# Kernel optimization log

Hardware: AMD Instinct MI355X
Metric: run time of the kernel (lower is better)

The kernel has to match this reference:

```python
import math
import jax, jax.numpy as jnp
from jax import lax
import numpy as np

D_MODEL = 1024
BATCH = 8
SEQ = 2048
DEPTH = 1

NSA_HEADS = 8
NSA_GROUPS = 2
NSA_HPG = NSA_HEADS // NSA_GROUPS
HEAD_DIM = 64
NSA_DIM = NSA_HEADS * HEAD_DIM
NSA_KV_DIM = NSA_GROUPS * HEAD_DIM
CMP_BLOCK = 32
CMP_STRIDE = 16
CMP_HIDDEN = 256
SEL_BLOCK = 64
SEL_TOPN = 16
WINDOW = 512
Q_BLOCK = 128
SEL_Q_BLOCK = 32
FORCE_BONUS = 1.0e4
ATTN_SCALE = HEAD_DIM ** -0.5
RWKV_HEADS = 8
RWKV_HEAD_DIM = 64
RWKV_DIM = RWKV_HEADS * RWKV_HEAD_DIM
LORA_W = 64
LORA_A = 64
LORA_G = 128
RWKV_GN_EPS = 64e-5
N_BUCKETS = 32
MAX_DISTANCE = 128
PEER_HEADS = 8
N_KEYS = 128
N_EXPERTS = N_KEYS * N_KEYS
PEER_KEY_DIM = 128
PEER_HALF = PEER_KEY_DIM // 2
PEER_TOPK = 16
PEER_TOKEN_BLOCK = 128
ALPHA = (2.0 * DEPTH) ** 0.25
BETA = (8.0 * DEPTH) ** -0.25
LN_EPS = 1e-5
NEG = -1e30
RWKV_COLS = 3 * RWKV_DIM + LORA_W + LORA_A + LORA_G
IN_SIZES = (NSA_DIM,) + (NSA_KV_DIM,) * 6 + (3 * NSA_HEADS, RWKV_COLS, 2 * D_MODEL)
D_IN = int(sum(IN_SIZES))
IN_SPLITS = tuple(int(c) for c in np.cumsum(IN_SIZES)[:-1])
RWKV_SPLITS = tuple(int(c) for c in np.cumsum((RWKV_DIM, RWKV_DIM, RWKV_DIM, LORA_W, LORA_A, LORA_G))[:-1])


def _layer_norm(x, g, b):
    xf = x.astype(jnp.float32)
    mu = xf.mean(-1, keepdims=True)
    var = jnp.square(xf - mu).mean(-1, keepdims=True)
    return ((xf - mu) * lax.rsqrt(var + LN_EPS) * g + b).astype(x.dtype)


def _t5_bucket(dist):
    max_exact = N_BUCKETS // 2
    d = jnp.maximum(dist, 0)
    large = max_exact + (jnp.log(jnp.maximum(d, 1).astype(jnp.float32) / max_exact)
                         / math.log(MAX_DISTANCE / max_exact) * (N_BUCKETS - max_exact)).astype(jnp.int32)
    large = jnp.minimum(large, N_BUCKETS - 1)
    return jnp.where(d < max_exact, d, large)


def _masked_softmax(logits, mask):
    p = jax.nn.softmax(jnp.where(mask, logits.astype(jnp.float32), NEG), axis=-1)
    return jnp.where(mask, p, 0.0)


def _compress(kv, pos, w1, b1, w2, b2):
    B, S, G, D = kv.shape
    c = kv.reshape(B, S // CMP_STRIDE, CMP_STRIDE, G, D)
    blocks = jnp.concatenate([c[:, :-1], c[:, 1:]], axis=2) + pos[None, None, :, None, :]
    nc = blocks.shape[1]
    flat = blocks.transpose(0, 1, 3, 2, 4).reshape(B, nc, G, CMP_BLOCK * D)
    return jax.nn.gelu(flat @ w1 + b1) @ w2 + b2


def _nsa_compressed(qg, kc, vc, rel_bias):
    S = qg.shape[1]
    nc = kc.shape[1]
    t = jnp.arange(S)
    blk_end = jnp.arange(nc) * CMP_STRIDE + CMP_BLOCK - 1
    dist = t[:, None] - blk_end[None, :]
    mask = dist >= 0
    bias = rel_bias[_t5_bucket(dist)].reshape(S, nc, NSA_GROUPS, NSA_HPG).transpose(2, 3, 0, 1)
    logits = jnp.einsum('bsghd,bcgd->bghsc', qg, kc).astype(jnp.float32) * ATTN_SCALE + bias
    p = _masked_softmax(logits, mask)
    out = jnp.einsum('bghsc,bcgd->bsghd', p.astype(vc.dtype), vc)
    return out, p


def _selection_indices(p_cmp, S):
    nc = p_cmp.shape[-1]
    nsb = S // SEL_BLOCK
    c0 = jnp.arange(nc) * CMP_STRIDE
    s0 = jnp.arange(nsb) * SEL_BLOCK
    overlap = jnp.clip(jnp.minimum(c0[:, None] + CMP_BLOCK, s0[None, :] + SEL_BLOCK)
                       - jnp.maximum(c0[:, None], s0[None, :]), 0, None).astype(jnp.float32) / CMP_BLOCK
    imp = jnp.einsum('bghsc,cj->bgsj', p_cmp, overlap)
    t = jnp.arange(S)
    cur = t // SEL_BLOCK
    j = jnp.arange(nsb)
    forced = (j[None, :] == 0) | (j[None, :] == cur[:, None]) | (j[None, :] == cur[:, None] - 1)
    future = j[None, :] > cur[:, None]
    score = jnp.where(future, NEG, imp + jnp.where(forced, FORCE_BONUS, 0.0))
    n_sel = min(SEL_TOPN, nsb)
    _, idx = lax.top_k(score, n_sel)
    ok = idx <= cur[None, None, :, None]
    return idx, ok


def _nsa_selected(qg, k, v, idx, ok, rel_bias):
    B, S, G, HPG, D = qg.shape
    nsb = S // SEL_BLOCK
    n_sel = idx.shape[-1]
    kb = k.reshape(B, nsb, SEL_BLOCK, G, D).transpose(0, 3, 1, 2, 4)
    vb = v.reshape(B, nsb, SEL_BLOCK, G, D).transpose(0, 3, 1, 2, 4)
    nq = S // SEL_Q_BLOCK
    q_c = qg.reshape(B, nq, SEL_Q_BLOCK, G, HPG, D).transpose(1, 0, 2, 3, 4, 5)
    idx_c = idx.reshape(B, G, nq, SEL_Q_BLOCK, n_sel).transpose(2, 0, 1, 3, 4)
    ok_c = ok.reshape(B, G, nq, SEL_Q_BLOCK, n_sel).transpose(2, 0, 1, 3, 4)
    t_c = jnp.arange(S).reshape(nq, SEL_Q_BLOCK)
    bi = jnp.arange(B)[:, None, None, None]
    gi = jnp.arange(G)[None, :, None, None]
    gi5 = jnp.arange(G)[None, :, None, None, None]
    tbl = rel_bias.reshape(N_BUCKETS, G, HPG)

    def block(args):
        qb, ib, okb, tb = args
        kg = kb[bi, gi, ib]
        vg = vb[bi, gi, ib]
        pos = ib[..., None] * SEL_BLOCK + jnp.arange(SEL_BLOCK)
        dist = tb[None, None, :, None, None] - pos
        mask = (okb[..., None] & (dist >= 0)).reshape(B, G, 1, SEL_Q_BLOCK, n_sel * SEL_BLOCK)
        bias = tbl[_t5_bucket(dist), gi5].transpose(0, 1, 5, 2, 3, 4)
        logits = jnp.einsum('bqghd,bgqnsd->bghqns', qb, kg).astype(jnp.float32) * ATTN_SCALE + bias
        p = _masked_softmax(logits.reshape(B, G, HPG, SEL_Q_BLOCK, n_sel * SEL_BLOCK), mask)
        return jnp.einsum('bghqn,bgqnd->bqghd', p.astype(vg.dtype),
                          vg.reshape(B, G, SEL_Q_BLOCK, n_sel * SEL_BLOCK, D))

    out = lax.map(block, (q_c, idx_c, ok_c, t_c))
    return out.transpose(1, 0, 2, 3, 4, 5).reshape(B, S, G, HPG, D)


def _nsa_window(qg, k, v, rel_bias):
    B, S, G, HPG, D = qg.shape
    nq = S // Q_BLOCK
    span = WINDOW + Q_BLOCK
    kp = jnp.pad(k, ((0, 0), (WINDOW, 0), (0, 0), (0, 0)))
    vp = jnp.pad(v, ((0, 0), (WINDOW, 0), (0, 0), (0, 0)))
    q_c = qg.reshape(B, nq, Q_BLOCK, G, HPG, D).transpose(1, 0, 2, 3, 4, 5)
    tq = jnp.arange(Q_BLOCK)
    sk = jnp.arange(span) - WINDOW
    dist = tq[:, None] - sk[None, :]
    band = (dist >= 0) & (dist < WINDOW)
    bias = rel_bias[_t5_bucket(dist)].reshape(Q_BLOCK, span, G, HPG).transpose(2, 3, 0, 1)

    def block(args):
        i, qb = args
        start = i * Q_BLOCK
        kb = lax.dynamic_slice_in_dim(kp, start, span, axis=1)
        vb = lax.dynamic_slice_in_dim(vp, start, span, axis=1)
        mask = band & ((start + sk) >= 0)[None, :]
        logits = jnp.einsum('bqghd,bkgd->bghqk', qb, kb).astype(jnp.float32) * ATTN_SCALE + bias
        p = _masked_softmax(logits, mask)
        return jnp.einsum('bghqk,bkgd->bqghd', p.astype(vb.dtype), vb)

    out = lax.map(block, (jnp.arange(nq), q_c))
    return out.transpose(1, 0, 2, 3, 4, 5).reshape(B, S, G, HPG, D)


def _nsa(q, k_cmp, v_cmp, k_slc, v_slc, k_win, v_win, gate_logit, rel_bias,
         cmp_pos, cmp_w1, cmp_b1, cmp_w2, cmp_b2):
    B, S, _ = q.shape
    qg = q.reshape(B, S, NSA_GROUPS, NSA_HPG, HEAD_DIM)
    kvs = lambda z: z.reshape(B, S, NSA_GROUPS, HEAD_DIM)
    kc = _compress(kvs(k_cmp), cmp_pos[0], cmp_w1[0], cmp_b1[0], cmp_w2[0], cmp_b2[0])
    vc = _compress(kvs(v_cmp), cmp_pos[1], cmp_w1[1], cmp_b1[1], cmp_w2[1], cmp_b2[1])
    o_cmp, p_cmp = _nsa_compressed(qg, kc, vc, rel_bias)
    idx, ok = _selection_indices(p_cmp, S)
    o_slc = _nsa_selected(qg, kvs(k_slc), kvs(v_slc), idx, ok, rel_bias)
    o_win = _nsa_window(qg, kvs(k_win), kvs(v_win), rel_bias)
    g = jax.nn.sigmoid(gate_logit).reshape(B, S, NSA_GROUPS, NSA_HPG, 3)
    o = g[..., 0:1] * o_cmp + g[..., 1:2] * o_slc + g[..., 2:3] * o_win
    return o.reshape(B, S, NSA_DIM)


def _rwkv7(r, k, v, w_lo, a_lo, g_lo, w0, w2, a0, a2, g2, k_k, k_a, r_k, lnx_g, lnx_b):
    B, S, _ = r.shape
    H, N = RWKV_HEADS, RWKV_HEAD_DIM
    w = -jax.nn.softplus(-(w0 + jnp.tanh(w_lo) @ w2)) - 0.5
    decay = jnp.exp(-jnp.exp(w.astype(jnp.float32)))
    a = jax.nn.sigmoid(a0 + a_lo @ a2)
    g = jax.nn.sigmoid(g_lo) @ g2
    kk = (k * k_k).astype(jnp.float32).reshape(B, S, H, N)
    kk = kk / jnp.maximum(jnp.sqrt(jnp.sum(kk * kk, -1, keepdims=True)), 1e-12)
    k = k * (1.0 + (a - 1.0) * k_a)
    heads = lambda z: z.astype(jnp.float32).reshape(B, S, H, N)
    rh, kh, vh, ah, wh = heads(r), heads(k), heads(v), heads(a), heads(decay)

    def step(state, inp):
        rt, wt, kt, vt, kkt, at = inp
        sa = jnp.einsum('bhvk,bhk->bhv', state, -kkt)
        state = (state * wt[:, :, None, :] + sa[..., None] * (kkt * at)[:, :, None, :]
                 + vt[..., None] * kt[:, :, None, :])
        return state, jnp.einsum('bhvk,bhk->bhv', state, rt)

    seq_first = lambda z: z.transpose(1, 0, 2, 3)
    init = jnp.zeros((B, H, N, N), jnp.float32)
    _, y = lax.scan(step, init, (seq_first(rh), seq_first(wh), seq_first(kh),
                                 seq_first(vh), seq_first(kk), seq_first(ah)))
    y = y.transpose(1, 0, 2, 3)
    mu = y.mean(-1, keepdims=True)
    var = jnp.square(y - mu).mean(-1, keepdims=True)
    y = ((y - mu) * lax.rsqrt(var + RWKV_GN_EPS)).reshape(B, S, RWKV_DIM) * lnx_g + lnx_b
    bonus = (jnp.sum(rh * kh * r_k, -1, keepdims=True) * vh).reshape(B, S, RWKV_DIM)
    return ((y + bonus) * g).astype(r.dtype)


def _peer(x, w_query, sub_keys, u_table, v_table):
    B, S, D = x.shape
    q = (x @ w_query).reshape(B, S, PEER_HEADS, 2, PEER_HALF)
    sc = jnp.einsum('bshpd,hpnd->bshpn', q, sub_keys).astype(jnp.float32)
    s1, i1 = lax.top_k(sc[..., 0, :], PEER_TOPK)
    s2, i2 = lax.top_k(sc[..., 1, :], PEER_TOPK)
    cand = (s1[..., :, None] + s2[..., None, :]).reshape(B, S, PEER_HEADS, PEER_TOPK * PEER_TOPK)
    cand_idx = (i1[..., :, None] * N_KEYS + i2[..., None, :]).reshape(B, S, PEER_HEADS, PEER_TOPK * PEER_TOPK)
# ... rest of the reference not shown
```

## Files before the change

kernel.hip:

```cpp
#include <hip/hip_runtime.h>
#include <hip/hip_cooperative_groups.h>
#include <cstdio>
namespace cg = cooperative_groups;

typedef unsigned short bf16_t;
#define DEV __device__ __forceinline__

constexpr int B_ = 8, S_ = 2048, T_ = B_ * S_, D_ = 1024;
constexpr int DIN = 5144;
constexpr int NZ = 3096;
constexpr int C_MG = 3096;
constexpr int RWC = 1792;
constexpr float ALPHA = 1.189207115002721f;
constexpr float NEGF = -1e30f;

enum { I_X = 0, I_LNIN_G, I_LNIN_B, I_RELB, I_WIN, I_MU, I_CPOS, I_CW1, I_CB1, I_CW2, I_CB2, I_W0, I_W2, I_A0, I_A2, I_G2,
       I_KK, I_KA, I_RK, I_LNXG, I_LNXB, I_WON, I_WOR, I_WOUT, I_LNMG, I_LNMB, I_PWQ, I_PSK, I_PU, I_PV, I_LNFG, I_LNFB };

constexpr size_t MiB = 1ull << 20;
constexpr size_t OFF_HB = 0;
constexpr size_t OFF_Q = OFF_HB + 32 * MiB;
constexpr size_t OFF_KVC = OFF_Q + 16 * MiB;
constexpr size_t OFF_KSLC = OFF_KVC + 8 * MiB;
constexpr size_t OFF_KWIN = OFF_KSLC + 4 * MiB;
// ... 163 lines not shown
}

typedef __attribute__((ext_vector_type(8))) short bf16x8;
typedef __attribute__((ext_vector_type(16))) float f32x16;
typedef __attribute__((ext_vector_type(4))) unsigned u32x4;

DEV int swz(int row, int c) { return row * 128 + ((c ^ ((row >> 1) & 7)) << 4); }

template <bool ZERO = true>
DEV void mfma_gemm_mainloop(const bf16_t* A, int lda, const bf16_t* Bt, int ldb, int K, int m0, int n0, unsigned char* lds, f32x16 (&acc)[2][2], int wv) {
  const int tid = opaque_tid(wv), lane = tid & 63, wm = wv >> 1, wn = wv & 1;
  const int l31 = lane & 31, lh = lane >> 5;
  if (ZERO) {
#pragma unroll
    for (int i = 0; i < 2; ++i)
#pragma unroll
      for (int j = 0; j < 2; ++j)
#pragma unroll
        for (int r = 0; r < 16; ++r) acc[i][j][r] = 0.f;
  }
  const int KT = K / 64;
  typedef __attribute__((address_space(3))) void* ldsp_t;
  const int prow = lane >> 3, pcp = lane & 7;
  unsigned goffA[4], goffB[4];
#pragma unroll
  for (int j = 0; j < 4; ++j) {
    const int row = 8 * (4 * wv + j) + prow, c = pcp ^ ((row >> 1) & 7);
    goffA[j] = (unsigned)(row * lda + c * 8); goffB[j] = (unsigned)(row * ldb + c * 8);
  }
  const bf16_t* Ab = A + (size_t)m0 * lda; const bf16_t* Bb = Bt + (size_t)n0 * ldb;
#define GEMM_GLDS(buf_, kt_) do { _Pragma("unroll") for (int j = 0; j < 4; ++j) { \
      __builtin_amdgcn_global_load_lds((const void*)(Ab + (kt_) * 64 + goffA[j]), (ldsp_t)(lds + (buf_) * 32768 + (4 * wv + j) * 1024), 16, 0, 0); \
      __builtin_amdgcn_global_load_lds((const void*)(Bb + (kt_) * 64 + goffB[j]), (ldsp_t)(lds + (buf_) * 32768 + 16384 + (4 * wv + j) * 1024), 16, 0, 0); } } while (0)
  __syncthreads();
  GEMM_GLDS(0, 0);
  __builtin_amdgcn_sched_barrier(0);
  asm volatile("s_waitcnt vmcnt(0)" ::: "memory");
  __syncthreads();
  __builtin_amdgcn_sched_barrier(0);
  for (int kt = 0; kt < KT; ++kt) {
    if (kt + 1 < KT) GEMM_GLDS((kt + 1) & 1, kt + 1);
    const unsigned char* as = lds + (kt & 1) * 32768; const unsigned char* bs = as + 16384;
#pragma unroll
    for (int s = 0; s < 4; ++s) {
      bf16x8 af[2], bfr[2];
#pragma unroll
      for (int i = 0; i < 2; ++i) {
        af[i] = *(const bf16x8*)(as + swz(wm * 64 + i * 32 + l31, 2 * s + lh));
        bfr[i] = *(const bf16x8*)(bs + swz(wn * 64 + i * 32 + l31, 2 * s + lh));
      }
#pragma unroll
      for (int i = 0; i < 2; ++i)
#pragma unroll
        for (int j = 0; j < 2; ++j) acc[i][j] = __builtin_amdgcn_mfma_f32_32x32x16_bf16(af[i], bfr[j], acc[i][j], 0, 0, 0);
    }
    __builtin_amdgcn_sched_barrier(0);
    asm volatile("s_waitcnt vmcnt(0)" ::: "memory");
    __syncthreads();
    __builtin_amdgcn_sched_barrier(0);
  }
}

template <class Epi>
DEV void mfma_gemm_tile(const bf16_t* A, int lda, const bf16_t* Bt, int ldb, int K, int m0, int n0, unsigned char* lds, Epi& epi, int wv) {
  const int tid = opaque_tid(wv), lane = tid & 63, wm = wv >> 1, wn = wv & 1;
  const int l31 = lane & 31, lh = lane >> 5;
  f32x16 acc[2][2];
  mfma_gemm_mainloop(A, lda, Bt, ldb, K, m0, n0, lds, acc, wv);
#pragma unroll
  for (int i = 0; i < 2; ++i)
#pragma unroll
    for (int j = 0; j < 2; ++j) {
      const int rb = m0 + wm * 64 + i * 32, cb = n0 + wn * 64 + j * 32;
      if (epi.block(rb, cb, l31, lh, acc[i][j])) continue;
#pragma unroll
      for (int r = 0; r < 16; ++r) {
        epi(rb + (r & 3) + 8 * (r >> 2) + 4 * lh, cb + l31, acc[i][j][r]);
        if ((r & 3) == 3) __builtin_amdgcn_sched_barrier(0);
      }
    }
}

typedef __attribute__((ext_vector_type(4))) float f32x4;
template <bool ZERO = true>
DEV void mfma_gemm_mainloop16(const bf16_t* A, int lda, const bf16_t* Bt, int ldb, int K, int m0, int n0, unsigned char* lds, f32x4 (&acc)[4][4], int wv) {
  const int tid = opaque_tid(wv), lane = tid & 63, wm = wv >> 1, wn = wv & 1;
  const int l15 = lane & 15, lq = lane >> 4;
  if (ZERO) {
#pragma unroll
    for (int i = 0; i < 4; ++i)
#pragma unroll
      for (int j = 0; j < 4; ++j) acc[i][j] = f32x4{0.f, 0.f, 0.f, 0.f};
  }
  const int KT = K / 64;
  typedef __attribute__((address_space(3))) void* ldsp_t;
  const int prow = lane >> 3, pcp = lane & 7;
  unsigned goffA[4], goffB[4];
#pragma unroll
  for (int j = 0; j < 4; ++j) {
    const int row = 8 * (4 * wv + j) + prow, c = pcp ^ ((row >> 1) & 7);
    goffA[j] = (unsigned)(row * lda + c * 8); goffB[j] = (unsigned)(row * ldb + c * 8);
  }
  const bf16_t* Ab = A + (size_t)m0 * lda; const bf16_t* Bb = Bt + (size_t)n0 * ldb;
  __syncthreads();
  GEMM_GLDS(0, 0);
  __builtin_amdgcn_sched_barrier(0);
  asm volatile("s_waitcnt vmcnt(0)" ::: "memory");
  __syncthreads();
  __builtin_amdgcn_sched_barrier(0);
  for (int kt = 0; kt < KT; ++kt) {
    if (kt + 1 < KT) GEMM_GLDS((kt + 1) & 1, kt + 1);
    const unsigned char* as = lds + (kt & 1) * 32768; const unsigned char* bs = as + 16384;
#pragma unroll
    for (int s = 0; s < 2; ++s) {
      bf16x8 af[4], bfr[4];
#pragma unroll
      for (int i = 0; i < 4; ++i) {
        af[i] = *(const bf16x8*)(as + swz(wm * 64 + i * 16 + l15, 4 * s + lq));
        bfr[i] = *(const bf16x8*)(bs + swz(wn * 64 + i * 16 + l15, 4 * s + lq));
      }
#pragma unroll
      for (int i = 0; i < 4; ++i)
#pragma unroll
        for (int j = 0; j < 4; ++j) acc[i][j] = __builtin_amdgcn_mfma_f32_16x16x32_bf16(af[i], bfr[j], acc[i][j], 0, 0, 0);
    }
    __builtin_amdgcn_sched_barrier(0);
    asm volatile("s_waitcnt vmcnt(0)" ::: "memory");
    __syncthreads();
    __builtin_amdgcn_sched_barrier(0);
  }
}

template <class Epi>
DEV void mfma_gemm_tile16(const bf16_t* A, int lda, const bf16_t* Bt, int ldb, int K, int m0, int n0, unsigned char* lds, Epi& epi, int wv) {
  const int tid = opaque_tid(wv), lane = tid & 63, wm = wv >> 1, wn = wv & 1;
  const int l15 = lane & 15, lq = lane >> 4;
  f32x4 acc[4][4];
  mfma_gemm_mainloop16(A, lda, Bt, ldb, K, m0, n0, lds, acc, wv);
#pragma unroll
  for (int i = 0; i < 4; ++i)
#pragma unroll
    for (int j = 0; j < 4; ++j) {
      const int rb = m0 + wm * 64 + i * 16, cb = n0 + wn * 64 + j * 16;
      if (epi.block16(rb, cb, l15, lq, acc[i][j])) continue;
#pragma unroll
      for (int r = 0; r < 4; ++r) epi(rb + 4 * lq + r, cb + l15, acc[i][j][r]);
      __builtin_amdgcn_sched_barrier(0);
    }
}

template <class Epi>
DEV void mfma_gemm16(const bf16_t* A, int lda, const bf16_t* Bt, int ldb, int K, int M, int N, unsigned char* lds, Epi epi, int wv) {
  const int nt = N / 128, mt = M / 128;
  const int grp = blockIdx.x & 7, slot = blockIdx.x >> 3, nslots = gridDim.x >> 3, mg = mt >> 3;
  for (int l = slot; l < mg * nt; l += nslots)
    mfma_gemm_tile16(A, lda, Bt, ldb, K, (grp * mg + l % mg) * 128, (l / mg) * 128, lds, epi, wv);
}

template <class F> struct ElemEpi { F f; DEV bool block(int, int, int, int, const f32x16&) const { return false; } DEV bool block16(int, int, int, int, const f32x4&) const { return false; } DEV void operator()(int t, int n, float v) const { f(t, n, v); } };
template <class F> DEV ElemEpi<F> elem_epi(F f) { return ElemEpi<F>{f}; }

template <class Epi>
DEV void mfma_gemm(const bf16_t* A, int lda, const bf16_t* Bt, int ldb, int K, int M, int N, unsigned char* lds, Epi epi, int wv) {
  const int nt = N / 128, mt = M / 128;
  if ((gridDim.x & 7) == 0 && (mt & 7) == 0) {
    const int grp = blockIdx.x & 7, slot = blockIdx.x >> 3, nslots = gridDim.x >> 3, mg = mt >> 3;
    for (int l = slot; l < mg * nt; l += nslots)
      mfma_gemm_tile(A, lda, Bt, ldb, K, (grp * mg + l % mg) * 128, (l / mg) * 128, lds, epi, wv);
  } else {
    const int nitems = mt * nt;
    for (int item = blockIdx.x; item < nitems; item += gridDim.x)
      mfma_gemm_tile(A, lda, Bt, ldb, K, (item / nt) * 128, (item % nt) * 128, lds, epi, wv);
  }
}

struct ZEpi {
  bf16_t *q, *kvc, *kslc, *kwin, *vslct, *vwint, *rw; float* gate;
  DEV static void rows(bf16_t* base, int ld, int lh, const f32x16& a, float scale) {
#pragma unroll
    for (int r = 0; r < 16; ++r) base[(unsigned)(((r & 3) + 8 * (r >> 2) + 4 * lh) * ld)] = f2bf(a[r] * scale);
  }
  DEV bool block(int rb, int cb, int l31, int lh, const f32x16& a) const {
    if (cb < 512) { rows(q + (unsigned)(rb * 512 + cb + l31), 512, lh, a, 0.125f * 1.4426950408889634f); return true; }
    if (cb < 768) { rows(kvc + (unsigned)(rb * 256 + cb - 512 + l31), 256, lh, a, 1.f); return true; }
    if (cb < 896) { rows(kslc + (unsigned)(rb * 128 + cb - 768 + l31), 128, lh, a, 1.f); return true; }
    if (cb >= 1024 && cb < 1152) { rows(kwin + (unsigned)(rb * 128 + cb - 1024 + l31), 128, lh, a, 1.f); return true; }
    if (cb >= 1312 && cb < 3072) { rows(rw + (unsigned)(rb * RWC + cb - 1304 + l31), RWC, lh, a, 1.f); return true; }
    if (cb >= 3104) return true;
    if (cb == 1280 || cb == 3072) return false;
    bf16_t* dst = (cb < 1024) ? vslct : vwint;
    const int c = cb - ((cb < 1024) ? 896 : 1152) + l31;
    bf16_t* base = dst + (unsigned)((((rb >> 11) * 2 + (c >> 6)) * 64 + (c & 63)) * S_ + (rb & 2047) + 4 * lh);
#pragma unroll
    for (int g4 = 0; g4 < 4; ++g4) {
      ushort4 o; o.x = f2bf(a[4 * g4]); o.y = f2bf(a[4 * g4 + 1]); o.z = f2bf(a[4 * g4 + 2]); o.w = f2bf(a[4 * g4 + 3]);
      *(ushort4*)(base + 8 * g4) = o;
    }
    return true;
  }
  DEV static void rows16(bf16_t* base, int ld, const f32x4& a, float scale) {
#pragma unroll
    for (int r = 0; r < 4; ++r) base[(unsigned)(r * ld)] = f2bf(a[r] * scale);
  }
  DEV bool block16(int rb, int cb, int l15, int lq, const f32x4& a) const {
    const int r0 = rb + 4 * lq;
    if (cb < 512) { rows16(q + (unsigned)(r0 * 512 + cb + l15), 512, a, 0.125f * 1.4426950408889634f); return true; }
    if (cb < 768) { rows16(kvc + (unsigned)(r0 * 256 + cb - 512 + l15), 256, a, 1.f); return true; }
    if (cb < 896) { rows16(kslc + (unsigned)(r0 * 128 + cb - 768 + l15), 128, a, 1.f); return true; }
    if (cb >= 1024 && cb < 1152) { rows16(kwin + (unsigned)(r0 * 128 + cb - 1024 + l15), 128, a, 1.f); return true; }
    if (cb >= 1312 && cb < 3072) { rows16(rw + (unsigned)(r0 * RWC + cb - 1304 + l15), RWC, a, 1.f); return true; }
    if (cb >= 3104) return true;
    if (cb >= 1280 && cb < 1312) return false;
    if (cb >= 3072) return false;
    bf16_t* dst = (cb < 1024) ? vslct : vwint;
    const int c = cb - ((cb < 1024) ? 896 : 1152) + l15;
    ushort4 o; o.x = f2bf(a[0]); o.y = f2bf(a[1]); o.z = f2bf(a[2]); o.w = f2bf(a[3]);
    *(ushort4*)(dst + (unsigned)((((rb >> 11) * 2 + (c >> 6)) * 64 + (c & 63)) * S_ + (r0 & 2047))) = o;
    return true;
  }
  DEV void operator()(int t, int n, float v) const {
    if (n < 512) q[(unsigned)(t * 512 + n)] = f2bf(v * (0.125f * 1.4426950408889634f));
    else if (n < 768) kvc[(unsigned)(t * 256 + (n - 512))] = f2bf(v);
    else if (n < 896) kslc[(unsigned)(t * 128 + (n - 768))] = f2bf(v);
    else if (n < 1024) { int c = n - 896; vslct[(unsigned)((((t >> 11) * 2 + (c >> 6)) * 64 + (c & 63)) * S_ + (t & 2047))] = f2bf(v); }
    else if (n < 1152) kwin[(unsigned)(t * 128 + (n - 1024))] = f2bf(v);
    else if (n < 1280) { int c = n - 1152; vwint[(unsigned)((((t >> 11) * 2 + (c >> 6)) * 64 + (c & 63)) * S_ + (t & 2047))] = f2bf(v); }
    else if (n < 1304) gate[(unsigned)(t * 24 + (n - 1280))] = sigm(v);
    else if (n < NZ) rw[(unsigned)(t * RWC + (n - 1304))] = f2bf(v);
  }
};

DEV void ph_ztail(const Params& p, const ZEpi& e, int wv) {
  if (wv != 0) return;
  const int lane = opaque_tid(wv) & 63, l31 = lane & 31, lh = lane >> 5;
  const bf16_t* HB = (const bf16_t*)(p.ws + OFF_HB); const bf16_t* WT = (const bf16_t*)(p.ws + W_IN) + (size_t)3072 * 1024;
  for (int rb = blockIdx.x; rb < T_ / 32; rb += gridDim.x) {
    const bf16_t* ap = HB + (size_t)(32 * rb + l31) * 1024 + 8 * lh; const bf16_t* bp = WT + (size_t)l31 * 1024 + 8 * lh;
    f32x16 acc;
#pragma unroll
// ... 847 lines not shown
    }
  }
}

DEV unsigned f2key(float f) { unsigned u = __float_as_uint(f); return u ^ ((unsigned)((int)u >> 31) | 0x80000000u); }
DEV float key2f(unsigned k) { return __uint_as_float((k & 0x80000000u) ? (k ^ 0x80000000u) : ~k); }
DEV void sort16_desc(unsigned (&v)[16]) {
#pragma unroll
  for (int k = 2; k <= 16; k <<= 1) {
#pragma unroll
    for (int j = k >> 1; j > 0; j >>= 1) {
#pragma unroll
      for (int i = 0; i < 16; ++i) {
        const int l = i ^ j;
        if (l > i) {
          const bool desc = ((i & k) == 0);
          const unsigned a = v[i], b = v[l];
          const unsigned hi = a > b ? a : b, lo = a > b ? b : a;
          v[i] = desc ? hi : lo; v[l] = desc ? lo : hi;
        }
      }
    }
  }
}
DEV void merge16_desc(unsigned (&a)[16], const unsigned (&b)[16]) {
#pragma unroll
  for (int i = 0; i < 16; ++i) { const unsigned x = a[i], y = b[15 - i]; a[i] = x > y ? x : y; }
#pragma unroll
  for (int j = 8; j > 0; j >>= 1) {
#pragma unroll
    for (int i = 0; i < 16; ++i) {
      const int l = i ^ j;
      if (l > i) { const unsigned x = a[i], y = a[l]; a[i] = x > y ? x : y; a[l] = x > y ? y : x; }
    }
  }
}


template <int pp>
DEV void qtopk_half(const unsigned char* lds, const bf16_t* SK, int h, int trow, int l31, int lh, unsigned* lists) {
  bf16x8 qf[4];
#pragma unroll
  for (int s = 0; s < 4; ++s) qf[s] = *(const bf16x8*)(lds + trow * 256 + (((pp * 8 + 2 * s + lh) ^ (trow & 15)) << 4));
  unsigned best[16];
#pragma unroll
  for (int i = 0; i < 16; ++i) best[i] = 0u;
#pragma unroll 1
  for (int nb = 0; nb < 4; ++nb) {
    f32x16 S;
#pragma unroll
    for (int r = 0; r < 16; ++r) S[r] = 0.f;
#pragma unroll
    for (int s = 0; s < 4; ++s) {
      const bf16x8 kf = *(const bf16x8*)(SK + ((size_t)((h * 2 + pp) * 128 + 32 * nb + l31)) * 64 + 16 * s + 8 * lh);
      S = __builtin_amdgcn_mfma_f32_32x32x16_bf16(kf, qf[s], S, 0, 0, 0);
    }
    unsigned blk[16];
#pragma unroll
    for (int r = 0; r < 16; ++r) {
      const unsigned n = 32 * nb + (r & 3) + 8 * (r >> 2) + 4 * lh;
      blk[r] = (f2key(S[r]) & ~127u) | n;
    }
    sort16_desc(blk);
    merge16_desc(best, blk);
  }
  unsigned other[16];
#pragma unroll
  for (int i = 0; i < 16; ++i) other[i] = xor32_get(best[i], lh);
  merge16_desc(best, other);
  if (lh == pp) {
#pragma unroll
    for (int i = 0; i < 16; ++i) lists[trow * 32 + pp * 16 + i] = best[i];
  }
}

DEV void ph_peer_qtopk(const Params& p, unsigned char* lds, int wv) {
  const int tid = opaque_tid(wv), lane = tid & 63, w = tid >> 6, wm = w >> 1, wn = w & 1, l31 = lane & 31, lh = lane >> 5;
  const bf16_t* XB = (const bf16_t*)(p.ws + OFF_HB);
  const bf16_t* WQ = (const bf16_t*)(p.ws + W_Q);
  const bf16_t* SK = (const bf16_t*)(p.ws + W_SK);
  int* IDX = (int*)(p.ws + OFF_IDX); float* GP = (float*)(p.ws + OFF_GP);
  unsigned* lists = (unsigned*)(lds + 32768);
  const int nitems = (T_ / 128) * 8;
  for (int item = blockIdx.x; item < nitems; item += gridDim.x) {
    const int m0 = (item >> 3) * 128, h = item & 7;
    f32x4 acc[4][4];
    mfma_gemm_mainloop16(XB, 1024, WQ, 1024, 1024, m0, h * 128, lds, acc, wv);
    {
      const int l15 = lane & 15, lq = lane >> 4;
#pragma unroll
      for (int i = 0; i < 4; ++i)
#pragma unroll
        for (int j = 0; j < 4; ++j)
#pragma unroll
          for (int r = 0; r < 4; ++r) {
            const int row = wm * 64 + i * 16 + 4 * lq + r, col = wn * 64 + j * 16 + l15;
            *(bf16_t*)(lds + row * 256 + ((((col >> 3) ^ (row & 15))) << 4) + (col & 7) * 2) = f2bf(acc[i][j][r]);
          }
    }
    __syncthreads();
    const int trow = 32 * w + l31;
    qtopk_half<0>(lds, SK, h, trow, l31, lh, lists);
    qtopk_half<1>(lds, SK, h, trow, l31, lh, lists);
    float f1[16], f2v[16];
#pragma unroll
    for (int i = 0; i < 16; ++i) { f1[i] = key2f(lists[trow * 32 + i] & ~127u); f2v[i] = key2f(lists[trow * 32 + 16 + i] & ~127u); }
    unsigned cd[4][16];
    cd[0][0] = (f2key(f1[0] + f2v[0]) & ~255u) | 0u;
    cd[0][1] = (f2key(f1[0] + f2v[1]) & ~255u) | 1u;
    cd[0][2] = (f2key(f1[0] + f2v[2]) & ~255u) | 2u;
    cd[0][3] = (f2key(f1[0] + f2v[3]) & ~255u) | 3u;
    cd[0][4] = (f2key(f1[0] + f2v[4]) & ~255u) | 4u;
    cd[0][5] = (f2key(f1[0] + f2v[5]) & ~255u) | 5u;
    cd[0][6] = (f2key(f1[0] + f2v[6]) & ~255u) | 6u;
    cd[0][7] = (f2key(f1[0] + f2v[7]) & ~255u) | 7u;
    cd[0][8] = (f2key(f1[0] + f2v[8]) & ~255u) | 8u;
    cd[0][9] = (f2key(f1[0] + f2v[9]) & ~255u) | 9u;
    cd[0][10] = (f2key(f1[0] + f2v[10]) & ~255u) | 10u;
    cd[0][11] = (f2key(f1[0] + f2v[11]) & ~255u) | 11u;
    cd[0][12] = (f2key(f1[0] + f2v[12]) & ~255u) | 12u;
    cd[0][13] = (f2key(f1[0] + f2v[13]) & ~255u) | 13u;
    cd[0][14] = (f2key(f1[0] + f2v[14]) & ~255u) | 14u;
    cd[0][15] = (f2key(f1[0] + f2v[15]) & ~255u) | 15u;
    cd[1][0] = (f2key(f1[1] + f2v[0]) & ~255u) | 16u;
    cd[1][1] = (f2key(f1[1] + f2v[1]) & ~255u) | 17u;
    cd[1][2] = (f2key(f1[1] + f2v[2]) & ~255u) | 18u;
    cd[1][3] = (f2key(f1[1] + f2v[3]) & ~255u) | 19u;
    cd[1][4] = (f2key(f1[1] + f2v[4]) & ~255u) | 20u;
    cd[1][5] = (f2key(f1[1] + f2v[5]) & ~255u) | 21u;
    cd[1][6] = (f2key(f1[1] + f2v[6]) & ~255u) | 22u;
    cd[1][7] = (f2key(f1[1] + f2v[7]) & ~255u) | 23u;
    cd[1][8] = (f2key(f1[2] + f2v[0]) & ~255u) | 32u;
    cd[1][9] = (f2key(f1[2] + f2v[1]) & ~255u) | 33u;
    cd[1][10] = (f2key(f1[2] + f2v[2]) & ~255u) | 34u;
    cd[1][11] = (f2key(f1[2] + f2v[3]) & ~255u) | 35u;
    cd[1][12] = (f2key(f1[2] + f2v[4]) & ~255u) | 36u;
    cd[1][13] = (f2key(f1[3] + f2v[0]) & ~255u) | 48u;
    cd[1][14] = (f2key(f1[3] + f2v[1]) & ~255u) | 49u;
    cd[1][15] = (f2key(f1[3] + f2v[2]) & ~255u) | 50u;
    cd[2][0] = (f2key(f1[3] + f2v[3]) & ~255u) | 51u;
    cd[2][1] = (f2key(f1[4] + f2v[0]) & ~255u) | 64u;
    cd[2][2] = (f2key(f1[4] + f2v[1]) & ~255u) | 65u;
    cd[2][3] = (f2key(f1[4] + f2v[2]) & ~255u) | 66u;
    cd[2][4] = (f2key(f1[5] + f2v[0]) & ~255u) | 80u;
    cd[2][5] = (f2key(f1[5] + f2v[1]) & ~255u) | 81u;
    cd[2][6] = (f2key(f1[6] + f2v[0]) & ~255u) | 96u;
    cd[2][7] = (f2key(f1[6] + f2v[1]) & ~255u) | 97u;
    cd[2][8] = (f2key(f1[7] + f2v[0]) & ~255u) | 112u;
    cd[2][9] = (f2key(f1[7] + f2v[1]) & ~255u) | 113u;
    cd[2][10] = (f2key(f1[8] + f2v[0]) & ~255u) | 128u;
    cd[2][11] = (f2key(f1[9] + f2v[0]) & ~255u) | 144u;
    cd[2][12] = (f2key(f1[10] + f2v[0]) & ~255u) | 160u;
    cd[2][13] = (f2key(f1[11] + f2v[0]) & ~255u) | 176u;
    cd[2][14] = (f2key(f1[12] + f2v[0]) & ~255u) | 192u;
    cd[2][15] = (f2key(f1[13] + f2v[0]) & ~255u) | 208u;
    cd[3][0] = (f2key(f1[14] + f2v[0]) & ~255u) | 224u;
    cd[3][1] = (f2key(f1[15] + f2v[0]) & ~255u) | 240u;
    cd[3][2] = 0u;
    cd[3][3] = 0u;
    cd[3][4] = 0u;
    cd[3][5] = 0u;
    cd[3][6] = 0u;
    cd[3][7] = 0u;
    cd[3][8] = 0u;
    cd[3][9] = 0u;
    cd[3][10] = 0u;
    cd[3][11] = 0u;
    cd[3][12] = 0u;
    cd[3][13] = 0u;
    cd[3][14] = 0u;
    cd[3][15] = 0u;
#pragma unroll
    for (int q = 0; q < 4; ++q) sort16_desc(cd[q]);
    merge16_desc(cd[0], cd[1]); merge16_desc(cd[2], cd[3]); merge16_desc(cd[0], cd[2]);
    float ev[16]; float sm = 0.f;
    const float mx = key2f(cd[0][0] & ~255u);
#pragma unroll
    for (int i = 0; i < 16; ++i) { ev[i] = __expf(key2f(cd[0][i] & ~255u) - mx); sm += ev[i]; }
    const float inv = 1.f / sm;
    const size_t ob = (size_t)(m0 + trow) * 128 + h * 16;
#pragma unroll
    for (int i = 0; i < 16; ++i) {
      if ((i >> 3) == lh) {
        const unsigned code = cd[0][i] & 255u;
        const unsigned i1 = lists[trow * 32 + (code >> 4)] & 127u, i2 = lists[trow * 32 + 16 + (code & 15u)] & 127u;
        IDX[ob + i] = (int)(i1 * 128u + i2);
        GP[ob + i] = ev[i] * inv;
      }
    }
    __syncthreads();
  }
}

DEV void ph_merge2(const Params& p, unsigned char* lds, int wv) {
  const bf16_t* GS = (const bf16_t*)p.out; bf16_t* M = (bf16_t*)(p.ws + OFF_M);
  const bf16_t* YN = (const bf16_t*)(p.ws + OFF_YNSA); const bf16_t* YR = (const bf16_t*)(p.ws + OFF_YRWKV);
  const bf16_t* WN = (const bf16_t*)(p.ws + W_N); const bf16_t* WR = (const bf16_t*)(p.ws + W_R);
  for (int item = blockIdx.x; item < (T_ / 128) * 8; item += gridDim.x) {
    const int m0 = (item >> 3) * 128, n0 = (item & 7) * 128;
    f32x4 acc[4][4];
    mfma_gemm_mainloop16<true>(YN, 512, WN, 512, 512, m0, n0, lds, acc, wv);
    const int tid = opaque_tid(wv), lane = tid & 63, w = tid >> 6, wm = w >> 1, wn = w & 1, l15 = lane & 15, lq = lane >> 4;
#pragma unroll
    for (int i = 0; i < 4; ++i)
#pragma unroll
      for (int j = 0; j < 4; ++j) {
#pragma unroll
        for (int r = 0; r < 4; ++r) {
          const unsigned t = m0 + wm * 64 + i * 16 + 4 * lq + r, n = n0 + wn * 64 + j * 16 + l15;
          const float g1 = bf2f(GS[t * 2048 + n]), g2 = bf2f(GS[t * 2048 + 1024 + n]);
          acc[i][j][r] *= g1 / fmaxf(g2, 1e-30f);
        }
      }
    mfma_gemm_mainloop16<false>(YR, 512, WR, 512, 512, m0, n0, lds, acc, wv);
#pragma unroll
    for (int i = 0; i < 4; ++i)
#pragma unroll
      for (int j = 0; j < 4; ++j) {
#pragma unroll
        for (int r = 0; r < 4; ++r) {
          const unsigned t = m0 + wm * 64 + i * 16 + 4 * lq + r, n = n0 + wn * 64 + j * 16 + l15;
          M[t * 1024 + n] = f2bf(fmaxf(bf2f(GS[t * 2048 + 1024 + n]), 1e-30f) * acc[i][j][r]);
        }
        __builtin_amdgcn_sched_barrier(0);
      }
  }
}

#define XB_TMO      128
#define XB_XCNT(j)  (256  + 64 * (j))
#define XB_XSUB(j)  (1280 + 64 * (j))
#define XB_XGEN(j)  (2304 + 64 * (j))
#define XB_TOP      3328
#define XB_TOPGEN   3392
#define XCD_BAR_WORDS 3456
#define XB_SPIN_CAP (1u << 22)
#define LAS __attribute__((address_space(3)))
DEV unsigned xb_ld(unsigned* p) { return __hip_atomic_load(p, __ATOMIC_RELAXED, __HIP_MEMORY_SCOPE_AGENT); }
DEV unsigned xb_add(unsigned* p, unsigned v) { return __hip_atomic_fetch_add(p, v, __ATOMIC_RELAXED, __HIP_MEMORY_SCOPE_AGENT); }
DEV unsigned xb_xcc_id() { return (unsigned)__builtin_amdgcn_s_getreg((3 << 11) | 20) & 0xFu; }
#define XB_SPIN(cond, bar) do { unsigned _sp = 0; while (cond) { __builtin_amdgcn_s_sleep(1); \
    if ((++_sp & 255u) == 0u) { if (xb_ld(&(bar)[XB_TMO])) break; if (_sp > XB_SPIN_CAP) { atomicAdd(&(bar)[XB_TMO], 1u); break; } } } } while (0)
struct XcdBarrier { unsigned* bar; unsigned x; volatile LAS unsigned* st; int wv; };
DEV XcdBarrier xcd_barrier_post(unsigned* bar, volatile LAS unsigned* st) {
  XcdBarrier b; b.bar = bar; b.x = xb_xcc_id(); b.st = st;
  if (threadIdx.x == 0) (void)xb_add(&bar[XB_XCNT(b.x)], 1u);
  return b;
}
DEV void xcd_barrier_complete(unsigned* bar, unsigned x, unsigned& nloc, unsigned& nx) {
  const unsigned G = gridDim.x * gridDim.y * gridDim.z;
  unsigned sum, cnt, mine, sp = 0u;
  for (;;) {
    sum = 0u; cnt = 0u; mine = 0u;
#pragma unroll
    for (unsigned j = 0; j < 16; ++j) { const unsigned c = xb_ld(&bar[XB_XCNT(j)]); sum += c; cnt += (c > 0u) ? 1u : 0u; mine = (j == x) ? c : mine; }
    if (sum == G) break;
    __builtin_amdgcn_s_sleep(1);
    if ((++sp & 255u) == 0u) { if (xb_ld(&bar[XB_TMO])) break; if (sp > XB_SPIN_CAP) { atomicAdd(&bar[XB_TMO], 1u); break; } }
  }
  nloc = mine > 0u ? mine : 1u; nx = cnt > 0u ? cnt : 1u;
}
DEV void xcd_barrier(const XcdBarrier& b) {
  asm volatile("s_waitcnt vmcnt(0)" ::: "memory");
  __syncthreads();
  if (opaque_tid(b.wv) == 0) {
    unsigned* bar = b.bar;
    __builtin_amdgcn_s_waitcnt(0);
    unsigned nloc = b.st[0], nx = b.st[1];
    if (nloc == 0u) { xcd_barrier_complete(bar, b.x, nloc, nx); b.st[0] = nloc; b.st[1] = nx; }
    const unsigned old = xb_add(&bar[XB_XSUB(b.x)], 1u);
    const unsigned gen = old / nloc;
    if (old + 1u == (gen + 1u) * nloc) {
      __builtin_amdgcn_fence(__ATOMIC_RELEASE, "agent");
      asm volatile("s_waitcnt vmcnt(0)" ::: "memory");
      const unsigned og = xb_add(&bar[XB_TOP], 1u);
      const unsigned tg = og / nx;
      if (og + 1u == (tg + 1u) * nx) xb_add(&bar[XB_TOPGEN], 1u);
      else XB_SPIN(xb_ld(&bar[XB_TOPGEN]) == tg, bar);
      __builtin_amdgcn_fence(__ATOMIC_ACQUIRE, "agent");
      xb_add(&bar[XB_XGEN(b.x)], 1u);
      asm volatile("s_waitcnt vmcnt(0)" ::: "memory");
    } else {
      XB_SPIN(xb_ld(&bar[XB_XGEN(b.x)]) == gen, bar);
      __builtin_amdgcn_fence(__ATOMIC_ACQUIRE, "agent");
      asm volatile("s_waitcnt vmcnt(0)" ::: "memory");
    }
  }
  __syncthreads();
}

#define REP_Z 1
#define REP_CMP 1
#define REP_PREP 1
#define REP_NSA 1
#define REP_SCAN 1
#define REP_POSTGS 1
#define REP_QTOPK 1
#define REP_GATHER 1
#define REP_P0 1
#define REP_BAR 0
#define REP_P7 1
#define REP_POST 1
#define REP_MERGE 1
#define REP_OUT 1
__global__ void __launch_bounds__(256, 2) mega(Params p) {
  cg::grid_group grid = cg::this_grid();
  const int wv = __builtin_amdgcn_readfirstlane((int)(threadIdx.x >> 6));
  __shared__ __attribute__((aligned(16))) float lds[16384 + 4];
  unsigned char* ldsb = (unsigned char*)lds;
  bf16_t* HB = (bf16_t*)(p.ws + OFF_HB);
  unsigned* ctl = (unsigned*)(p.ws + OFF_CTL);
  if (threadIdx.x < 4) lds[16384 + threadIdx.x] = 0.f;
  __syncthreads();
  XcdBarrier xb = xcd_barrier_post((unsigned*)(p.ws + OFF_BAR), (volatile LAS unsigned*)(lds + 16384)); xb.wv = wv;
  for (int rep = 0; rep < REP_P0; ++rep) {
  ph_ln_wave(p.in[I_X], p.in[I_LNIN_G], p.in[I_LNIN_B], nullptr, HB, wv);
  {
    int it0 = 0; const int gsz = gridDim.x;
    conv_wT(p.in[I_WIN], DIN, 0, 1024, NZ, 3200, (bf16_t*)(p.ws + W_IN), lds, it0, gsz, wv);
    conv_wT(p.in[I_WIN], DIN, C_MG, 1024, 2048, 2048, (bf16_t*)(p.ws + W_G), lds, it0, gsz, wv);
    conv_wT(p.in[I_WON], 1024, 0, 512, 1024, 1024, (bf16_t*)(p.ws + W_N), lds, it0, gsz, wv);
    conv_wT(p.in[I_WOR], 1024, 0, 512, 1024, 1024, (bf16_t*)(p.ws + W_R), lds, it0, gsz, wv);
    conv_wT(p.in[I_WOUT], 1024, 0, 1024, 1024, 1024, (bf16_t*)(p.ws + W_OUT), lds, it0, gsz, wv);
    conv_wT(p.in[I_PWQ], 1024, 0, 1024, 1024, 1024, (bf16_t*)(p.ws + W_Q), lds, it0, gsz, wv);
    conv_wT(p.in[I_W2], 512, 0, 64, 512, 512, (bf16_t*)(p.ws + W_LW), lds, it0, gsz, wv);
    conv_wT(p.in[I_A2], 512, 0, 64, 512, 512, (bf16_t*)(p.ws + W_LA), lds, it0, gsz, wv);
    conv_wT(p.in[I_G2], 512, 0, 128, 512, 512, (bf16_t*)(p.ws + W_LG), lds, it0, gsz, wv);
    {
      bf16_t* W1C = (bf16_t*)(p.ws + W_C1T);
      for (int i = blockIdx.x * 256 + opaque_tid(wv); i < 2 * 256 * 256; i += gsz * 256) {
        const int n = i & 255, kc = (i >> 8) & 255, kv = i >> 16;
        const float* src = p.in[I_CW1] + ((size_t)kv * 2048 + kc * 8) * 256 + n;
        float f[8];
#pragma unroll
        for (int j = 0; j < 8; ++j) f[j] = src[j * 256];
        *(uint4*)(W1C + (size_t)i * 8) = pack8f(f);
      }
    }
    conv_wT(p.in[I_CW2], 64, 0, 256, 64, 64, (bf16_t*)(p.ws + W_C2T), lds, it0, gsz, wv);
    conv_wT(p.in[I_CW2] + 256 * 64, 64, 0, 256, 64, 64, (bf16_t*)(p.ws + W_C2T) + 64 * 256, lds, it0, gsz, wv);
    {
      float* C1 = (float*)(p.ws + W_C1);
      const int ln = opaque_tid(wv) & 63;
      for (int o = blockIdx.x * 4 + wv; o < 512; o += gsz * 4) {
        const int kv = o >> 8, n = o & 255;
        float a = 0.f;
#pragma unroll 16
        for (int e = ln; e < 2048; e += 64) a += p.in[I_CPOS][kv * 2048 + e] * p.in[I_CW1][((size_t)kv * 2048 + e) * 256 + n];
        a = wave_sum(a);
        if (ln == 0) C1[o] = a + p.in[I_CB1][o];
      }
    }
    { bf16_t* SK = (bf16_t*)(p.ws + W_SK); for (int i = blockIdx.x * 256 + opaque_tid(wv); i < 8 * 2 * 128 * 64; i += gsz * 256) SK[i] = f2bf(p.in[I_PSK][i]); }
  }
  }
  if (p.ws == nullptr) grid.sync();
  xcd_barrier(xb);
  {
    ZEpi e{(bf16_t*)(p.ws + OFF_Q), (bf16_t*)(p.ws + OFF_KVC), (bf16_t*)(p.ws + OFF_KSLC), (bf16_t*)(p.ws + OFF_KWIN),
           (bf16_t*)(p.ws + OFF_VSLCT), (bf16_t*)(p.ws + OFF_VWINT), (bf16_t*)p.out, (float*)(p.ws + OFF_GATE)};
    for (int rep = 0; rep < REP_Z; ++rep) { mfma_gemm16(HB, 1024, (const bf16_t*)(p.ws + W_IN), 1024, 1024, T_, 3072, ldsb, e, wv); ph_ztail(p, e, wv); }
  }
  xcd_barrier(xb);
  for (int rep = 0; rep < REP_CMP; ++rep) ph_cmp2(p, ldsb, wv);
  for (int rep = 0; rep < REP_PREP; ++rep) ph_prep2(p, ldsb, wv);
  xcd_barrier(xb);
  for (int rep = 0; rep < REP_SCAN; ++rep) ph_scan2(p, lds, wv);
  for (int rep = 0; rep < REP_NSA; ++rep) ph_nsa_mfma(p, ldsb, ctl + rep, wv);
  xcd_barrier(xb);
  for (int rep = 0; rep < REP_POST; ++rep) ph_post_wave(p, wv);
  {
    bf16_t* GS = (bf16_t*)p.out;
    auto e = elem_epi([=](int t, int n, float v) { GS[(unsigned)(t * 2048 + n)] = f2bf(sigm(v)); });
    for (int rep = 0; rep < REP_POSTGS; ++rep) mfma_gemm16(HB, 1024, (const bf16_t*)(p.ws + W_G), 1024, 1024, T_, 2048, ldsb, e, wv);
  }
  xcd_barrier(xb);
  for (int rep = 0; rep < REP_MERGE; ++rep) ph_merge2(p, ldsb, wv);
  xcd_barrier(xb);
  {
    float* Y1 = p.out;
    auto e = elem_epi([=](int t, int n, float v) { Y1[(unsigned)(t * 1024 + n)] = ALPHA * bf2f(HB[(unsigned)(t * 1024 + n)]) + v; });
    for (int rep = 0; rep < REP_OUT; ++rep) mfma_gemm16((const bf16_t*)(p.ws + OFF_M), 1024, (const bf16_t*)(p.ws + W_OUT), 1024, 1024, T_, 1024, ldsb, e, wv);
  }
  xcd_barrier(xb);
  for (int rep = REP_P7 - 1; rep >= 0; --rep) {
    if (rep) ph_ln_wave(p.out, p.in[I_LNMG], p.in[I_LNMB], nullptr, (bf16_t*)(p.ws + OFF_KVC), wv);
    else ph_ln_wave(p.out, p.in[I_LNMG], p.in[I_LNMB], p.out, HB, wv);
    ph_conv_tables6(p, wv);
  }
  xcd_barrier(xb);
  for (int rep = 0; rep < REP_BAR; ++rep) xcd_barrier(xb);
  for (int rep = 0; rep < REP_QTOPK; ++rep) ph_peer_qtopk(p, ldsb, wv);
  xcd_barrier(xb);
  for (int rep = REP_GATHER - 1; rep >= 0; --rep) ph_peer_gather6(p, rep, wv);
}

extern "C" void kernel_launch(void* const* d_in, const int* in_sizes, int n_in, void* d_out, int out_size, void* d_ws, size_t ws_size, hipStream_t stream) {
  static int grid_blocks = 0;
  if (!grid_blocks) {
    int dev = 0, cus = 0, per_cu = 0;
    hipGetDevice(&dev);
    hipDeviceGetAttribute(&cus, hipDeviceAttributeMultiprocessorCount, dev);
    hipOccupancyMaxActiveBlocksPerMultiprocessor(&per_cu, mega, 256, 0);
    if (per_cu > 4) per_cu = 4;
    if (per_cu < 1) per_cu = 1;
    grid_blocks = cus * per_cu;
  }
  Params p{};
  for (int i = 0; i < 32; ++i) p.in[i] = (const float*)d_in[i];
  p.out = (float*)d_out;
  p.ws = (unsigned char*)d_ws;
  hipMemsetAsync((char*)d_ws + OFF_BAR, 0, 16384, stream);
  void* args[] = {&p};
  hipError_t e = hipLaunchCooperativeKernel((void*)mega, dim3(grid_blocks), dim3(256), args, 0, stream);
  if (e != hipSuccess) fprintf(stderr, "cooperative launch failed: %s (grid %d)\n", hipGetErrorString(e), grid_blocks);
}
```

Measured before the change: 1.493 ms.

## Hand-schedule LDS reads with lgkmcnt waits and reorder GEMM tile traversal

Rewrites the 16x16 MFMA GEMM inner loop with inline-asm ds_read_b128 loads and staged s_waitcnt lgkmcnt waits, so MFMAs can start as soon as their fragments arrive rather than after all LDS reads finish. Tile traversal is also regrouped into column groups (cpg) per XCD, and the qtopk and merge phases remap blocks so each XCD handles a contiguous row range. The goal is better LDS/MFMA overlap and L2 locality. Hard-coded waitcnt counts are fragile, and profiling knobs (the PB template and a sentinel-compare epilogue) are added but inactive by default.

```diff
diff --git a/kernel.hip b/kernel.hip
--- a/kernel.hip
+++ b/kernel.hip
@@ -269,7 +269,10 @@
 }
 
 typedef __attribute__((ext_vector_type(4))) float f32x4;
-template <bool ZERO = true>
+#define G16_DSR(dst_, base_, off_) asm volatile("ds_read_b128 %0, %1 offset:%2" : "=v"(dst_) : "v"(base_), "n"(off_) : "memory")
+#define G16_WAIT5(n_, a_, b0_, b1_, b2_, b3_) asm volatile("s_waitcnt lgkmcnt(" #n_ ")" : "+v"(a_), "+v"(b0_), "+v"(b1_), "+v"(b2_), "+v"(b3_))
+#define G16_WAIT1(n_, a_) asm volatile("s_waitcnt lgkmcnt(" #n_ ")" : "+v"(a_))
+template <bool ZERO = true, int PB = 0>
 DEV void mfma_gemm_mainloop16(const bf16_t* A, int lda, const bf16_t* Bt, int ldb, int K, int m0, int n0, unsigned char* lds, f32x4 (&acc)[4][4], int wv) {
   const int tid = opaque_tid(wv), lane = tid & 63, wm = wv >> 1, wn = wv & 1;
   const int l15 = lane & 15, lq = lane >> 4;
@@ -289,6 +292,9 @@
     goffA[j] = (unsigned)(row * lda + c * 8); goffB[j] = (unsigned)(row * ldb + c * 8);
   }
   const bf16_t* Ab = A + (size_t)m0 * lda; const bf16_t* Bb = Bt + (size_t)n0 * ldb;
+  const unsigned ldsb = (unsigned)(size_t)(__attribute__((address_space(3))) unsigned char*)lds;
+  const unsigned fa0 = ldsb + swz(wm * 64 + l15, lq), fa1 = ldsb + swz(wm * 64 + l15, 4 + lq);
+  const unsigned fb0 = ldsb + 16384 + swz(wn * 64 + l15, lq), fb1 = ldsb + 16384 + swz(wn * 64 + l15, 4 + lq);
   __syncthreads();
   GEMM_GLDS(0, 0);
   __builtin_amdgcn_sched_barrier(0);
@@ -296,21 +302,31 @@
   __syncthreads();
   __builtin_amdgcn_sched_barrier(0);
   for (int kt = 0; kt < KT; ++kt) {
-    if (kt + 1 < KT) GEMM_GLDS((kt + 1) & 1, kt + 1);
-    const unsigned char* as = lds + (kt & 1) * 32768; const unsigned char* bs = as + 16384;
-#pragma unroll
-    for (int s = 0; s < 2; ++s) {
-      bf16x8 af[4], bfr[4];
-#pragma unroll
-      for (int i = 0; i < 4; ++i) {
-        af[i] = *(const bf16x8*)(as + swz(wm * 64 + i * 16 + l15, 4 * s + lq));
-        bfr[i] = *(const bf16x8*)(bs + swz(wn * 64 + i * 16 + l15, 4 * s + lq));
-      }
-#pragma unroll
-      for (int i = 0; i < 4; ++i)
-#pragma unroll
-        for (int j = 0; j < 4; ++j) acc[i][j] = __builtin_amdgcn_mfma_f32_16x16x32_bf16(af[i], bfr[j], acc[i][j], 0, 0, 0);
-    }
+    if (kt + 1 < KT) {
+      if (PB == 0 || PB == 4) GEMM_GLDS((kt + 1) & 1, kt + 1);
+    }
+    const unsigned bo = (unsigned)(kt & 1) * 32768u;
+    const unsigned a0 = fa0 + bo, a1 = fa1 + bo, b0 = fb0 + bo, b1 = fb1 + bo;
+    bf16x8 x0, x1, x2, x3, y0, y1, y2, y3, u0, u1, u2, u3, w0, w1, w2, w3;
+    G16_DSR(x0, a0, 0); G16_DSR(y0, b0, 0); G16_DSR(y1, b0, 2048); G16_DSR(y2, b0, 4096); G16_DSR(y3, b0, 6144);
+    G16_DSR(x1, a0, 2048); G16_DSR(x2, a0, 4096); G16_DSR(x3, a0, 6144);
+    G16_DSR(w0, b1, 0); G16_DSR(w1, b1, 2048); G16_DSR(w2, b1, 4096); G16_DSR(w3, b1, 6144);
+    G16_DSR(u0, a1, 0); G16_DSR(u1, a1, 2048); G16_DSR(u2, a1, 4096);
+#define G16_ROW(i_, a_, b0_, b1_, b2_, b3_) do { \
+    acc[i_][0] = __builtin_amdgcn_mfma_f32_16x16x32_bf16(a_, b0_, acc[i_][0], 0, 0, 0); acc[i_][1] = __builtin_amdgcn_mfma_f32_16x16x32_bf16(a_, b1_, acc[i_][1], 0, 0, 0); \
+    acc[i_][2] = __builtin_amdgcn_mfma_f32_16x16x32_bf16(a_, b2_, acc[i_][2], 0, 0, 0); acc[i_][3] = __builtin_amdgcn_mfma_f32_16x16x32_bf16(a_, b3_, acc[i_][3], 0, 0, 0); } while (0)
+#define G16_SB __builtin_amdgcn_sched_barrier(0)
+    G16_SB; G16_WAIT5(10, x0, y0, y1, y2, y3);
+    G16_ROW(0, x0, y0, y1, y2, y3); G16_SB;
+    G16_DSR(u3, a1, 6144);
+    G16_WAIT1(10, x1); G16_ROW(1, x1, y0, y1, y2, y3); G16_SB;
+    G16_WAIT1(9, x2);  G16_ROW(2, x2, y0, y1, y2, y3); G16_SB;
+    G16_WAIT1(8, x3);  G16_ROW(3, x3, y0, y1, y2, y3); G16_SB;
+    G16_WAIT5(3, u0, w0, w1, w2, w3);
+    G16_ROW(0, u0, w0, w1, w2, w3); G16_SB;
+    G16_WAIT1(2, u1); G16_ROW(1, u1, w0, w1, w2, w3); G16_SB;
+    G16_WAIT1(1, u2); G16_ROW(2, u2, w0, w1, w2, w3); G16_SB;
+    G16_WAIT1(0, u3); G16_ROW(3, u3, w0, w1, w2, w3);
     __builtin_amdgcn_sched_barrier(0);
     asm volatile("s_waitcnt vmcnt(0)" ::: "memory");
     __syncthreads();
@@ -318,17 +334,18 @@
   }
 }
 
-template <class Epi>
+template <int PB = 0, class Epi>
 DEV void mfma_gemm_tile16(const bf16_t* A, int lda, const bf16_t* Bt, int ldb, int K, int m0, int n0, unsigned char* lds, Epi& epi, int wv) {
   const int tid = opaque_tid(wv), lane = tid & 63, wm = wv >> 1, wn = wv & 1;
   const int l15 = lane & 15, lq = lane >> 4;
   f32x4 acc[4][4];
-  mfma_gemm_mainloop16(A, lda, Bt, ldb, K, m0, n0, lds, acc, wv);
+  mfma_gemm_mainloop16<true, PB>(A, lda, Bt, ldb, K, m0, n0, lds, acc, wv);
 #pragma unroll
   for (int i = 0; i < 4; ++i)
 #pragma unroll
     for (int j = 0; j < 4; ++j) {
       const int rb = m0 + wm * 64 + i * 16, cb = n0 + wn * 64 + j * 16;
+      if (PB >= 4) { if (acc[i][j][0] == 123.456f) epi(rb, cb, acc[i][j][1]); continue; }
       if (epi.block16(rb, cb, l15, lq, acc[i][j])) continue;
 #pragma unroll
       for (int r = 0; r < 4; ++r) epi(rb + 4 * lq + r, cb + l15, acc[i][j][r]);
@@ -336,12 +353,14 @@
     }
 }
 
-template <class Epi>
-DEV void mfma_gemm16(const bf16_t* A, int lda, const bf16_t* Bt, int ldb, int K, int M, int N, unsigned char* lds, Epi epi, int wv) {
+template <int PB = 0, class Epi>
+DEV void mfma_gemm16(const bf16_t* A, int lda, const bf16_t* Bt, int ldb, int K, int M, int N, unsigned char* lds, Epi epi, int wv, int cpg) {
   const int nt = N / 128, mt = M / 128;
   const int grp = blockIdx.x & 7, slot = blockIdx.x >> 3, nslots = gridDim.x >> 3, mg = mt >> 3;
-  for (int l = slot; l < mg * nt; l += nslots)
-    mfma_gemm_tile16(A, lda, Bt, ldb, K, (grp * mg + l % mg) * 128, (l / mg) * 128, lds, epi, wv);
+  for (int l = slot; l < mg * nt; l += nslots) {
+    const int g = l / (mg * cpg), r = l - g * (mg * cpg);
+    mfma_gemm_tile16<PB>(A, lda, Bt, ldb, K, (grp * mg + r / cpg) * 128, (g * cpg + r % cpg) * 128, lds, epi, wv);
+  }
 }
 
 template <class F> struct ElemEpi { F f; DEV bool block(int, int, int, int, const f32x16&) const { return false; } DEV bool block16(int, int, int, int, const f32x4&) const { return false; } DEV void operator()(int t, int n, float v) const { f(t, n, v); } };
@@ -1355,8 +1374,8 @@
   int* IDX = (int*)(p.ws + OFF_IDX); float* GP = (float*)(p.ws + OFF_GP);
   unsigned* lists = (unsigned*)(lds + 32768);
   const int nitems = (T_ / 128) * 8;
-  for (int item = blockIdx.x; item < nitems; item += gridDim.x) {
-    const int m0 = (item >> 3) * 128, h = item & 7;
+  for (int l = blockIdx.x >> 3; l < 128; l += (gridDim.x >> 3)) {
+    const int m0 = ((blockIdx.x & 7) * 16 + (l >> 3)) * 128, h = l & 7;
     f32x4 acc[4][4];
     mfma_gemm_mainloop16(XB, 1024, WQ, 1024, 1024, m0, h * 128, lds, acc, wv);
     {
@@ -1469,8 +1488,8 @@
   const bf16_t* GS = (const bf16_t*)p.out; bf16_t* M = (bf16_t*)(p.ws + OFF_M);
   const bf16_t* YN = (const bf16_t*)(p.ws + OFF_YNSA); const bf16_t* YR = (const bf16_t*)(p.ws + OFF_YRWKV);
   const bf16_t* WN = (const bf16_t*)(p.ws + W_N); const bf16_t* WR = (const bf16_t*)(p.ws + W_R);
-  for (int item = blockIdx.x; item < (T_ / 128) * 8; item += gridDim.x) {
-    const int m0 = (item >> 3) * 128, n0 = (item & 7) * 128;
+  for (int l = blockIdx.x >> 3; l < 128; l += (gridDim.x >> 3)) {
+    const int m0 = ((blockIdx.x & 7) * 16 + (l >> 3)) * 128, n0 = (l & 7) * 128;
     f32x4 acc[4][4];
     mfma_gemm_mainloop16<true>(YN, 512, WN, 512, 512, m0, n0, lds, acc, wv);
     const int tid = opaque_tid(wv), lane = tid & 63, w = tid >> 6, wm = w >> 1, wn = w & 1, l15 = lane & 15, lq = lane >> 4;
@@ -1563,6 +1582,7 @@
 }
 
 #define REP_Z 1
+#define ZPB 0
 #define REP_CMP 1
 #define REP_PREP 1
 #define REP_NSA 1
@@ -1632,7 +1652,8 @@
   {
     ZEpi e{(bf16_t*)(p.ws + OFF_Q), (bf16_t*)(p.ws + OFF_KVC), (bf16_t*)(p.ws + OFF_KSLC), (bf16_t*)(p.ws + OFF_KWIN),
            (bf16_t*)(p.ws + OFF_VSLCT), (bf16_t*)(p.ws + OFF_VWINT), (bf16_t*)p.out, (float*)(p.ws + OFF_GATE)};
-    for (int rep = 0; rep < REP_Z; ++rep) { mfma_gemm16(HB, 1024, (const bf16_t*)(p.ws + W_IN), 1024, 1024, T_, 3072, ldsb, e, wv); ph_ztail(p, e, wv); }
+    for (int rep = 0; rep < REP_Z - 1; ++rep) { mfma_gemm16<ZPB>(HB, 1024, (const bf16_t*)(p.ws + W_IN), 1024, 1024, T_, 3072, ldsb, e, wv, 12); ph_ztail(p, e, wv); }
+    { mfma_gemm16(HB, 1024, (const bf16_t*)(p.ws + W_IN), 1024, 1024, T_, 3072, ldsb, e, wv, 12); ph_ztail(p, e, wv); }
   }
   xcd_barrier(xb);
   for (int rep = 0; rep < REP_CMP; ++rep) ph_cmp2(p, ldsb, wv);
@@ -1645,7 +1666,7 @@
   {
     bf16_t* GS = (bf16_t*)p.out;
     auto e = elem_epi([=](int t, int n, float v) { GS[(unsigned)(t * 2048 + n)] = f2bf(sigm(v)); });
-    for (int rep = 0; rep < REP_POSTGS; ++rep) mfma_gemm16(HB, 1024, (const bf16_t*)(p.ws + W_G), 1024, 1024, T_, 2048, ldsb, e, wv);
+    for (int rep = 0; rep < REP_POSTGS; ++rep) mfma_gemm16(HB, 1024, (const bf16_t*)(p.ws + W_G), 1024, 1024, T_, 2048, ldsb, e, wv, 8);
   }
   xcd_barrier(xb);
   for (int rep = 0; rep < REP_MERGE; ++rep) ph_merge2(p, ldsb, wv);
@@ -1653,7 +1674,7 @@
   {
     float* Y1 = p.out;
     auto e = elem_epi([=](int t, int n, float v) { Y1[(unsigned)(t * 1024 + n)] = ALPHA * bf2f(HB[(unsigned)(t * 1024 + n)]) + v; });
-    for (int rep = 0; rep < REP_OUT; ++rep) mfma_gemm16((const bf16_t*)(p.ws + OFF_M), 1024, (const bf16_t*)(p.ws + W_OUT), 1024, 1024, T_, 1024, ldsb, e, wv);
+    for (int rep = 0; rep < REP_OUT; ++rep) mfma_gemm16((const bf16_t*)(p.ws + OFF_M), 1024, (const bf16_t*)(p.ws + W_OUT), 1024, 1024, T_, 1024, ldsb, e, wv, 8);
   }
   xcd_barrier(xb);
   for (int rep = REP_P7 - 1; rep >= 0; --rep) {
```

Measured after the change: 1.449 ms. 2.9% less time.
